# Kernel optimization log

Measured on AMD Instinct MI355X. Metric: run time of the kernel, lower is better.

The kernel has to match this reference:

```python
"""Hybrid streaming-encoder trunk: 4 interleaved layers (stick-breaking attention / S5 state space).

Each layer i (residual stream x: (BATCH, SEQ, D_MODEL)):
  x = x + 1/2 * SwiGLU(RMSNorm(x))                          macaron first half-step FFN
  h = RMSNorm(x); one combined input projection h @ W_in, columns split into
      [token-mixer head groups | memory-query heads]
  token mixer = mixer (i mod 2): 0 -> stick-breaking attention (12 heads x 128),
                                 1 -> S5 diagonal complex SSM (96 groups of 16 channels,
                                      64 complex states each) + GELU/GLU
  memory cross-attention: 4 heads x 128 into RMSNorm(mem), QK-norm, softmax over 256 tokens
  x = x + concat(token mixer out, memory out) @ W_out          single output projection
  x = x + 1/2 * SwiGLU(RMSNorm(x))                          macaron second half-step FFN
All temporal mixing is frame-causal (stick-breaking reads strictly earlier frames, the SSM
runs forward in time), which implies chunk-causality for chunks of CHUNK frames.
Inputs: x (BATCH, SEQ, D_MODEL), mem (BATCH, 256, D_MODEL), per-layer stacked weights.
Output: (BATCH, SEQ, D_MODEL).
"""
import math
import jax, jax.numpy as jnp
from jax import lax

D_MODEL = 2048
BATCH = 2
SEQ = 8192
DEPTH = 4

N_MEM = 256
N_MIXERS = 2
N_A = (DEPTH + 1) // 2
N_B = DEPTH // 2
HEAD_DIM = 128
MEM_W = D_MODEL // 4
MEM_HEADS = MEM_W // HEAD_DIM
TOK_W = D_MODEL - MEM_W
SB_HEADS = TOK_W // HEAD_DIM
SB_BLOCK = 128
S5_GROUP = 16
S5_GROUPS = TOK_W // S5_GROUP
S5_STATE = 64
FFN_DIM = 256 * math.ceil(8 * D_MODEL / 3 / 256)
EPS = 1e-6


def rms_norm(x, g):
    x32 = x.astype(jnp.float32)
    y = x32 * lax.rsqrt(jnp.mean(x32 * x32, axis=-1, keepdims=True) + EPS) * g.astype(jnp.float32)
    return y.astype(x.dtype)


def swiglu_ffn(h, w_gu, w_down):
    g, u = jnp.split(h @ w_gu, 2, axis=-1)
    return (jax.nn.silu(g) * u) @ w_down


def stick_breaking_attention(q, k, v):
    """q, k, v: (B, L, H, d). A[t,s] = sigmoid(z_ts) * prod_{s<j<t} (1 - sigmoid(z_tj)), s < t."""
    B, L, H, d = q.shape
    q, k, v = (a.transpose(0, 2, 1, 3) for a in (q, k, v))
    scale = 1.0 / math.sqrt(d)
    outs = []
    for qs in range(0, L, SB_BLOCK):
        qe = qs + SB_BLOCK
        z = jnp.einsum("bhqd,bhkd->bhqk", q[:, :, qs:qe], k[:, :, :qe]).astype(jnp.float32) * scale
        t_idx = qs + jnp.arange(SB_BLOCK)[:, None]
        s_idx = jnp.arange(qe)[None, :]
        before = s_idx < t_idx
        log_not = jnp.where(before, jax.nn.log_sigmoid(-z), 0.0)
        between = lax.cumsum(log_not, axis=3, reverse=True) - log_not
        w = jnp.where(before, jnp.exp(jax.nn.log_sigmoid(z) + between), 0.0)
        outs.append(jnp.einsum("bhqk,bhkd->bhqd", w.astype(v.dtype), v[:, :, :qe]))
    o = jnp.concatenate(outs, axis=2)
    return o.transpose(0, 2, 1, 3).reshape(B, L, H * d)


def _ssm_combine(left, right):
    a_l, b_l = left
    a_r, b_r = right
    return (a_r * a_l, a_r * b_l + b_r)


def s5_glu(u, log_dt, a_re, a_im, b_re, b_im, c_re, c_im, d_skip, w_glu):
    """u: (B, L, TOK_W). Grouped MIMO diagonal complex SSM with ZOH, then GELU + GLU."""
    B, L, _ = u.shape
    f32 = jnp.float32
    dt = jnp.exp(log_dt.astype(f32))[:, None]
    lam = lax.complex(a_re.astype(f32), a_im.astype(f32))
    a_bar = jnp.exp(lam * dt)
    b = lax.complex(b_re.astype(f32), b_im.astype(f32))
    b_bar = ((a_bar - 1.0) / lam)[..., None] * b
    c = lax.complex(c_re.astype(f32), c_im.astype(f32))
    uc = u.astype(f32).reshape(B, L, S5_GROUPS, S5_GROUP)
    bu = jnp.einsum("gnc,blgc->blgn", b_bar, uc.astype(jnp.complex64))
    a_elems = jnp.broadcast_to(a_bar[None, None], bu.shape)
    _, states = lax.associative_scan(_ssm_combine, (a_elems, bu), axis=1)
    y = jnp.einsum("gcn,blgn->blgc", c, states).real + d_skip.astype(f32).reshape(S5_GROUPS, S5_GROUP) * uc
    y = jax.nn.gelu(y.reshape(B, L, TOK_W))
    y = y * jax.nn.sigmoid(y @ w_glu.astype(f32))
    return y.astype(u.dtype)


def memory_cross_attention(q, mem_h, w_mem_kv, q_gain, k_gain):
    """q: (B, L, MEM_W) from the combined projection; mem_h: (B, M, D)."""
    B, L, _ = q.shape
    M = mem_h.shape[1]
    k, v = jnp.split(mem_h @ w_mem_kv, 2, axis=-1)
    q = rms_norm(q.reshape(B, L, MEM_HEADS, HEAD_DIM), q_gain)
    k = rms_norm(k.reshape(B, M, MEM_HEADS, HEAD_DIM), k_gain)
    v = v.reshape(B, M, MEM_HEADS, HEAD_DIM)
    s = jnp.einsum("blhd,bmhd->bhlm", q, k).astype(jnp.float32) / math.sqrt(HEAD_DIM)
    p = jax.nn.softmax(s, axis=-1).astype(v.dtype)
    o = jnp.einsum("bhlm,bmhd->blhd", p, v)
    return o.reshape(B, L, MEM_W)


def setup_inputs(seed: int = 0) -> dict:
    key = jax.random.key(seed)
    ks = jax.random.split(key, 32)
    f32 = jnp.float32

    def nrm(k, shape, fan_in):
        return jax.random.normal(k, shape, f32) * fan_in ** -0.5

    def gain(k, shape):
        return 1.0 + 0.02 * jax.random.normal(k, shape, f32)

    G, N, C = S5_GROUPS, S5_STATE, S5_GROUP
    return dict(
        x=jax.random.normal(ks[0], (BATCH, SEQ, D_MODEL), f32),
        mem=jax.random.normal(ks[1], (BATCH, N_MEM, D_MODEL), f32),
        ffn1_norm=gain(ks[2], (DEPTH, D_MODEL)),
        ffn1_w_gu=nrm(ks[3], (DEPTH, D_MODEL, 2 * FFN_DIM), D_MODEL),
        ffn1_w_down=nrm(ks[4], (DEPTH, FFN_DIM, D_MODEL), FFN_DIM),
        mix_norm=gain(ks[5], (DEPTH, D_MODEL)),
        mem_norm=gain(ks[6], (DEPTH, D_MODEL)),
        w_mem_kv=nrm(ks[7], (DEPTH, D_MODEL, 2 * MEM_W), D_MODEL),
        xq_norm=gain(ks[8], (DEPTH, HEAD_DIM)),
        xk_norm=gain(ks[9], (DEPTH, HEAD_DIM)),
        w_out=nrm(ks[10], (DEPTH, TOK_W + MEM_W, D_MODEL), TOK_W + MEM_W),
        ffn2_norm=gain(ks[11], (DEPTH, D_MODEL)),
        ffn2_w_gu=nrm(ks[12], (DEPTH, D_MODEL, 2 * FFN_DIM), D_MODEL),
        ffn2_w_down=nrm(ks[13], (DEPTH, FFN_DIM, D_MODEL), FFN_DIM),
        sb_w_in=nrm(ks[14], (N_A, D_MODEL, 3 * TOK_W + MEM_W), D_MODEL),
        s5_w_in=nrm(ks[15], (N_B, D_MODEL, TOK_W + MEM_W), D_MODEL),
        s5_log_dt=jax.random.uniform(ks[16], (N_B, G), f32, math.log(1e-3), math.log(1e-1)),
        s5_a_re=-0.5 + 0.01 * jax.random.normal(ks[17], (N_B, G, N), f32),
        s5_a_im=jnp.pi * jnp.arange(N, dtype=f32) + 0.01 * jax.random.normal(ks[18], (N_B, G, N), f32),
        s5_b_re=nrm(ks[19], (N_B, G, N, C), 2 * C),
        s5_b_im=nrm(ks[20], (N_B, G, N, C), 2 * C),
        s5_c_re=nrm(ks[21], (N_B, G, C, N), 2 * N),
        s5_c_im=nrm(ks[22], (N_B, G, C, N), 2 * N),
        s5_d=jax.random.normal(ks[23], (N_B, TOK_W), f32),
        s5_w_glu=nrm(ks[24], (N_B, TOK_W, TOK_W), TOK_W),
    )


def reference(x, mem, ffn1_norm, ffn1_w_gu, ffn1_w_down, mix_norm, mem_norm, w_mem_kv,
              xq_norm, xk_norm, w_out, ffn2_norm, ffn2_w_gu, ffn2_w_down, sb_w_in,
              s5_w_in, s5_log_dt, s5_a_re, s5_a_im, s5_b_re, s5_b_im, s5_c_re, s5_c_im,
              s5_d, s5_w_glu):
    B, L, _ = x.shape
    for i in range(DEPTH):
        x = x + 0.5 * swiglu_ffn(rms_norm(x, ffn1_norm[i]), ffn1_w_gu[i], ffn1_w_down[i])
        h = rms_norm(x, mix_norm[i])
        j = i // N_MIXERS
        if i % N_MIXERS == 0:
            q, k, v, q_mem = jnp.split(h @ sb_w_in[j], [TOK_W, 2 * TOK_W, 3 * TOK_W], axis=-1)
            shp = (B, L, SB_HEADS, HEAD_DIM)
            tok = stick_breaking_attention(q.reshape(shp), k.reshape(shp), v.reshape(shp))
        else:
            u, q_mem = jnp.split(h @ s5_w_in[j], [TOK_W], axis=-1)
            tok = s5_glu(u, s5_log_dt[j], s5_a_re[j], s5_a_im[j], s5_b_re[j], s5_b_im[j],
                         s5_c_re[j], s5_c_im[j], s5_d[j], s5_w_glu[j])
        mem_h = rms_norm(mem, mem_norm[i])
        cross = memory_cross_attention(q_mem, mem_h, w_mem_kv[i], xq_norm[i], xk_norm[i])
        x = x + jnp.concatenate([tok, cross], axis=-1) @ w_out[i]
        x = x + 0.5 * swiglu_ffn(rms_norm(x, ffn2_norm[i]), ffn2_w_gu[i], ffn2_w_down[i])
    return x
```

## Files before the change

kernel.hip:

```cpp
#include <hip/hip_runtime.h>
#include <cstdio>
#include <cstdint>

#define LAS __attribute__((address_space(3)))
#define GAS __attribute__((address_space(1)))
typedef unsigned short bf16;
typedef short bf16x8 __attribute__((ext_vector_type(8)));
typedef short bf16x4 __attribute__((ext_vector_type(4)));
typedef float f32x4 __attribute__((ext_vector_type(4)));
typedef float f32x2 __attribute__((ext_vector_type(2)));
typedef unsigned u32x4 __attribute__((ext_vector_type(4)));
typedef unsigned u32x2 __attribute__((ext_vector_type(2)));
typedef unsigned long long u64;
__device__ __forceinline__ float rss2f(u64 v) { return __builtin_fmaf((float)(unsigned)(v >> 32), 4096.0f, (float)(unsigned)v * (1.0f / 1048576.0f)); }

constexpr int BATCH = 2, SEQ = 8192, DM = 2048, DEPTH = 4, M = BATCH * SEQ;
constexpr int NMEM = 256, HD = 128, MEMW = 512, MEMHEADS = 4, TOKW = 1536, SBH = 12;
constexpr int FFN = 5632, S5G = 96, S5C = 16, S5N = 64;
constexpr int PROJ_SB = 3584;
constexpr int PROJ_S5 = 2048;
constexpr int S5T = 256, S5NC = SEQ / S5T, S5T_LOG2 = 8;
constexpr float EPS = 1e-6f;

constexpr size_t MiB = 1u << 20;
constexpr size_t WS_CTL = 0, CTL_ZERO_BYTES = 3 * MiB;
constexpr size_t WS_RSS = 1 * MiB;
constexpr size_t SZ_GU = (size_t)2 * FFN * DM * 2, SZ_DN = (size_t)DM * FFN * 2, SZ_OUT = (size_t)DM * DM * 2, SZ_KV = (size_t)1024 * DM * 2;
constexpr size_t SZ_INSB = (size_t)5120 * DM * 2, SZ_INS5 = (size_t)DM * DM * 2, SZ_GLU = (size_t)TOKW * TOKW * 2;
constexpr size_t WS_WGU1 = 3 * MiB;
constexpr size_t WS_WDN1 = WS_WGU1 + 4 * SZ_GU;
constexpr size_t WS_WGU2 = WS_WDN1 + 4 * SZ_DN;
constexpr size_t WS_WDN2 = WS_WGU2 + 4 * SZ_GU;
constexpr size_t WS_WOUT = WS_WDN2 + 4 * SZ_DN;
constexpr size_t WS_WKV = WS_WOUT + 4 * SZ_OUT;
constexpr size_t WS_WINSB = WS_WKV + 4 * SZ_KV;
constexpr size_t WS_WINS5 = WS_WINSB + 2 * SZ_INSB;
constexpr size_t WS_WGLU = WS_WINS5 + 2 * SZ_INS5;
constexpr size_t WS_XN = WS_WGLU + 2 * SZ_GLU;
constexpr size_t WS_ACT = WS_XN + (size_t)M * DM * 2;
constexpr size_t WS_PROJ = WS_ACT + (size_t)M * FFN * 2;
constexpr size_t WS_VT = WS_PROJ + (size_t)M * PROJ_SB * 2;
constexpr size_t WS_TOK = WS_VT + (size_t)TOKW * M * 2;
constexpr size_t WS_MEMH = WS_TOK + (size_t)M * DM * 2;
constexpr size_t WS_KVM = WS_MEMH + (size_t)4 * 512 * DM * 2;
constexpr size_t WS_KN = WS_KVM + (size_t)4 * 512 * 1024 * 2;
constexpr size_t WS_VTM = WS_KN + (size_t)4 * 2 * 4 * 256 * 128 * 2;
constexpr size_t WS_BBAR = WS_VTM + (size_t)4 * 2 * 4 * 256 * 128 * 2;
constexpr size_t WS_CCAT = WS_BBAR + (size_t)2 * 96 * 128 * 16 * 2;
constexpr size_t WS_ABAR = WS_CCAT + (size_t)2 * 96 * 16 * 128 * 2;
constexpr size_t WS_E = WS_ABAR + (size_t)2 * 96 * 64 * 16;
constexpr size_t WS_RK = WS_E + (size_t)2 * 96 * S5NC * 64 * 8;
constexpr size_t WS_END = WS_RK + (size_t)M * 4;
constexpr int CW_BAR = 4096;

constexpr int RING_BYTES = 131072;
constexpr int LDS_BYTES = 163840;
constexpr int LDSCTL_OFF = LDS_BYTES - 512, MISC_OFF = LDSCTL_OFF + 320;
constexpr int XK_ROWB = 256 + 16, XV_ROWB = 512 + 16, XV_OFF = 256 * XK_ROWB, X_STAGE_BYTES = XV_OFF + 128 * XV_ROWB;
static_assert(X_STAGE_BYTES <= LDSCTL_OFF, "cross-attention K/V image fits under the LDS control words");

namespace pg8 {
constexpr int BM = 256, BK = 64, HALF = 128, HTB = HALF * BK * 2, STAGE_BYTES = 8 * HTB, NXCD = 8, WGM = 8;
__host__ __device__ __forceinline__ int lds_byte(int r, int c) { const int st = (r >> 4) * 2 + (c >> 5), rr = r & 15, cc = c & 31, ob = rr * 64 + cc * 2; return st * 1024 + (ob ^ (((ob >> 9) & 1) << 5)); }
__host__ __device__ __forceinline__ void stage_rc(int b, int& R, int& C) { const int st = b / 1024, sb = b % 1024, swz = sb ^ (((sb >> 9) & 1) << 5); R = (st >> 1) * 16 + swz / 64; C = (st & 1) * 32 + (swz % 64) / 2; }
__host__ __device__ __forceinline__ int perm32(int rho) { const int n = rho >> 4, i = rho & 15; return 8 * (i >> 2) + 4 * n + (i & 3); }

struct Unit { int pm, pn, sel; };
struct TileOrder {
    int nM, nN, nwg;
    __device__ __forceinline__ void init(int Mr, int Nc) { nM = Mr / BM; nN = Nc / BM; nwg = nM * nN; }
    __device__ __forceinline__ void map(int L, int& pm, int& pn) const {
        int wgid = L; { const int q = nwg / NXCD, r = nwg % NXCD, xcd = wgid % NXCD, off = wgid / NXCD; wgid = (xcd < r ? xcd * (q + 1) : r * (q + 1) + (xcd - r) * q) + off; }
        const int nig = WGM * nN, gid = wgid / nig, fm = gid * WGM, gsz = (nM - fm) < WGM ? (nM - fm) : WGM;
        pm = fm + ((wgid % nig) % gsz); pn = (wgid % nig) / gsz;
    }
};
struct DualSched {
    TileOrder t1, t2; const char *A1, *B1, *A2, *B2; size_t tstep; int G, c;
    __device__ __forceinline__ bool next(int i, Unit& u) const {
        const int L = i * G + c;
        if (L < t1.nwg) { t1.map(L, u.pm, u.pn); u.sel = 0; return true; }
        if (L < t1.nwg + t2.nwg) { t2.map(L - t1.nwg, u.pm, u.pn); u.sel = 1; return true; }
        return false;
    }
    __device__ __forceinline__ const char* a_ptr(const Unit& u) const { return (u.sel ? A2 : A1) + (size_t)u.pm * tstep; }
    __device__ __forceinline__ const char* b_ptr(const Unit& u) const { return (u.sel ? B2 : B1) + (size_t)u.pn * tstep; }
};
struct KvSched {
    const char *A, *B; size_t tstep; int G, c;
    __device__ __forceinline__ bool next(int i, Unit& u) const { const int L = i * G + c; if (L >= 32) return false; const int layer = L >> 3; u.pm = 2 * layer + (L & 1); u.pn = 4 * layer + ((L >> 1) & 3); u.sel = 0; return true; }
    __device__ __forceinline__ const char* a_ptr(const Unit& u) const { return A + (size_t)u.pm * tstep; }
    __device__ __forceinline__ const char* b_ptr(const Unit& u) const { return B + (size_t)u.pn * tstep; }
};

__device__ __forceinline__ unsigned cvt_pk_bf16(float lo, float hi) { unsigned r; asm volatile("v_cvt_pk_bf16_f32 %0, %1, %2" : "=v"(r) : "v"(lo), "v"(hi)); return r; }
__device__ __forceinline__ float fexp(float x) { return __builtin_amdgcn_exp2f(x * 1.4426950408889634f); }
__device__ __forceinline__ float flog(float x) { return __builtin_amdgcn_logf(x) * 0.6931471805599453f; }
__device__ __forceinline__ float fsigmoid(float x) { return __builtin_amdgcn_rcpf(1.0f + fexp(-x)); }

struct EpiSwiGLU {
    static constexpr bool PERM = true;
    struct Pre { u64 rs[8]; };
    bf16* O; int ldc; const u64* rss;
    __device__ __forceinline__ void prefetch(Pre& p, const Unit& u, int wr, int fr) const {
        const GAS u64* r = (const GAS u64*)rss + u.pm * BM + wr * 64 + fr;
// ... 308 lines not shown
    for (int o = 1; o < 64; o <<= 1) v += __shfl_xor(v, o);
    return v;
}
__device__ __forceinline__ void transpose_item(const float* W, int K, int N, bf16* WT, int k0, int n0, int drow0, LAS float* scr, int lane, const float* gain = nullptr) {
    const int c = lane & 7, rq = lane >> 3;
    const GAS float* src = (const GAS float*)W + (size_t)(k0 + rq) * N + n0 + 4 * c;
    f32x4 v[8];
#pragma unroll
    for (int i = 0; i < 8; ++i) v[i] = *(const GAS f32x4*)(src + (size_t)(8 * i) * N);
    f32x4 g0 = (f32x4){1.f, 1.f, 1.f, 1.f}, g1 = g0;
    if (gain) { g0 = *(const GAS f32x4*)((const GAS float*)gain + k0 + 8 * c); g1 = *(const GAS f32x4*)((const GAS float*)gain + k0 + 8 * c + 4); }
#pragma unroll
    for (int i = 0; i < 8; ++i) { LAS float* d = scr + (8 * i + rq) * 33 + 4 * c; d[0] = v[i].x; d[1] = v[i].y; d[2] = v[i].z; d[3] = v[i].w; }
    LDS_WAIT(); asm volatile("" ::: "memory");
#pragma unroll
    for (int j = 0; j < 4; ++j) { const int n = rq + 8 * j; const LAS float* s = scr + (8 * c) * 33 + n;
        u32x4 o; o.x = pk2(s[0 * 33] * g0.x, s[1 * 33] * g0.y); o.y = pk2(s[2 * 33] * g0.z, s[3 * 33] * g0.w); o.z = pk2(s[4 * 33] * g1.x, s[5 * 33] * g1.y); o.w = pk2(s[6 * 33] * g1.z, s[7 * 33] * g1.w);
        *(GAS u32x4*)(WT + (size_t)(drow0 + n) * K + k0 + 8 * c) = o; }
    LDS_WAIT(); asm volatile("" ::: "memory");
}
__device__ __forceinline__ void rms_row_to_bf16(const float* xrow, const float* gain, bf16* orow, int lane) {
    const GAS f32x4* xr = (const GAS f32x4*)xrow + lane; const GAS f32x4* gr = (const GAS f32x4*)gain + lane;
    f32x4 v[8]; float s = 0.f;
#pragma unroll
    for (int j = 0; j < 8; ++j) { v[j] = xr[64 * j]; s += (v[j].x * v[j].x + v[j].y * v[j].y) + (v[j].z * v[j].z + v[j].w * v[j].w); }
    const float r = 1.0f / sqrtf(wave_sum(s) * (1.0f / DM) + EPS);
    GAS u32x2* o8 = (GAS u32x2*)orow + lane;
#pragma unroll
    for (int j = 0; j < 8; ++j) { const f32x4 g = gr[64 * j]; u32x2 w; w.x = pk2(v[j].x * r * g.x, v[j].y * r * g.y); w.y = pk2(v[j].z * r * g.z, v[j].w * r * g.w); o8[64 * j] = w; }
}

__device__ __forceinline__ double d_exp(double x) {
    const double k = __builtin_rint(x * 1.4426950408889634074); const double r = (x - k * 0.693147180369123816490) - k * 1.90821492927058770002e-10;
    double p = 1.0 / 6227020800.0;
    p = p * r + 1.0 / 479001600.0; p = p * r + 1.0 / 39916800.0; p = p * r + 1.0 / 3628800.0; p = p * r + 1.0 / 362880.0; p = p * r + 1.0 / 40320.0; p = p * r + 1.0 / 5040.0;
    p = p * r + 1.0 / 720.0; p = p * r + 1.0 / 120.0; p = p * r + 1.0 / 24.0; p = p * r + 1.0 / 6.0; p = p * r + 0.5; p = p * r + 1.0; p = p * r + 1.0;
    const long long ki = (long long)k; const double sc = __builtin_bit_cast(double, (unsigned long long)(ki + 1023) << 52);
    return p * sc;
}
__device__ __forceinline__ void d_sincos(double x, double& s, double& c) {
    const double k = __builtin_rint(x * 0.63661977236758134308); const double r = (x - k * 1.57079632673412561417) - k * 6.07710050650619224932e-11;
    const double r2 = r * r;
    double ps = -1.0 / 121645100408832000.0;
    ps = ps * r2 + 1.0 / 355687428096000.0; ps = ps * r2 - 1.0 / 1307674368000.0; ps = ps * r2 + 1.0 / 6227020800.0; ps = ps * r2 - 1.0 / 39916800.0; ps = ps * r2 + 1.0 / 362880.0;
    ps = ps * r2 - 1.0 / 5040.0; ps = ps * r2 + 1.0 / 120.0; ps = ps * r2 - 1.0 / 6.0; ps = ps * r2 + 1.0; ps = ps * r;
    double pc = 1.0 / 6402373705728000.0;
    pc = -pc; pc = pc * r2 + 1.0 / 20922789888000.0; pc = pc * r2 - 1.0 / 87178291200.0; pc = pc * r2 + 1.0 / 479001600.0; pc = pc * r2 - 1.0 / 3628800.0; pc = pc * r2 + 1.0 / 40320.0;
    pc = pc * r2 - 1.0 / 720.0; pc = pc * r2 + 1.0 / 24.0; pc = pc * r2 - 0.5; pc = pc * r2 + 1.0;
    const int q = ((int)k) & 3;
    s = (q == 0) ? ps : (q == 1) ? pc : (q == 2) ? -ps : -pc;
    c = (q == 0) ? pc : (q == 1) ? -ps : (q == 2) ? -pc : ps;
}

__device__ __forceinline__ void sb_attn_wave(const bf16* PROJ_, const bf16* VT_, bf16* TOK_, const float* rk_, int b, int h, int qt2, int lane, LAS unsigned char* stg) {
    const GAS bf16* PROJ = (const GAS bf16*)PROJ_; const GAS bf16* VT = (const GAS bf16*)VT_; GAS bf16* TOK = (GAS bf16*)TOK_;
    const GAS float* RK = (const GAS float*)rk_ + (size_t)b * SEQ;
    const int fr = lane & 15, fq = lane >> 4;
    const int t0 = qt2 * 32;
    const size_t rowbase = (size_t)b * SEQ;
    bf16x8 qf[2][4]; float scl[2]; int tq[2];
#pragma unroll
    for (int qi = 0; qi < 2; ++qi) { tq[qi] = t0 + 16 * qi + fr;
        const GAS bf16* qp = PROJ + (rowbase + tq[qi]) * PROJ_SB + h * HD + 8 * fq;
#pragma unroll
        for (int ks = 0; ks < 4; ++ks) qf[qi][ks] = *(const GAS bf16x8*)(qp + 32 * ks);
        scl[qi] = (0.08838834764831845f * 1.4426950408889634f) * RK[tq[qi]]; }
    f32x4 o[2][8];
#pragma unroll
    for (int qi = 0; qi < 2; ++qi)
#pragma unroll
        for (int dt = 0; dt < 8; ++dt) o[qi][dt] = (f32x4){0.f, 0.f, 0.f, 0.f};
    float C[2] = {0.f, 0.f};
    const GAS bf16* kbase = PROJ + (rowbase + 8 * (fr >> 2) + (fr & 3)) * PROJ_SB + TOKW + h * HD + 8 * fq;
    const GAS bf16* vbase = VT + (size_t)(h * HD + fr) * M + rowbase + 8 * fq;
#pragma unroll 1
    for (int kp = t0 >> 5; kp >= 0; --kp) {
        const int kb = kp * 32;
        f32x4 s[2][2];
#pragma unroll
        for (int qi = 0; qi < 2; ++qi) { s[qi][0] = (f32x4){0.f, 0.f, 0.f, 0.f}; s[qi][1] = (f32x4){0.f, 0.f, 0.f, 0.f}; }
        const GAS bf16* k0p = kbase + (size_t)kb * PROJ_SB; const GAS bf16* k1p = k0p + (size_t)4 * PROJ_SB;
#pragma unroll
        for (int ks = 0; ks < 4; ++ks) { const bf16x8 k0 = *(const GAS bf16x8*)(k0p + 32 * ks), k1 = *(const GAS bf16x8*)(k1p + 32 * ks);
#pragma unroll
            for (int qi = 0; qi < 2; ++qi) { s[qi][0] = mfma16(k0, qf[qi][ks], s[qi][0]); s[qi][1] = mfma16(k1, qf[qi][ks], s[qi][1]); } }
        bf16x8 vf[8];
#pragma unroll
        for (int dt = 0; dt < 8; ++dt) vf[dt] = *(const GAS bf16x8*)(vbase + (size_t)(16 * dt) * M + kb);
        float rk[2][4];
        { const f32x4 r0 = *(const GAS f32x4*)(RK + kb + 8 * fq), r1 = *(const GAS f32x4*)(RK + kb + 8 * fq + 4);
#pragma unroll
          for (int r = 0; r < 4; ++r) { rk[0][r] = r0[r]; rk[1][r] = r1[r]; } }
#pragma unroll
        for (int qi = 0; qi < 2; ++qi) {
            float ln[2][4], zz[2][4]; bool valid[2][4];
#pragma unroll
            for (int T = 0; T < 2; ++T)
#pragma unroll
                for (int r = 0; r < 4; ++r) { const float z = s[qi][T][r] * scl[qi] * rk[T][r]; valid[T][r] = (kb + 8 * fq + 4 * T + r) < tq[qi];
                    const float e = __builtin_amdgcn_exp2f(-fabsf(z)); const float sp = fmaxf(z, 0.f) + __builtin_amdgcn_logf(1.0f + e);
                    ln[T][r] = valid[T][r] ? -sp : 0.f; zz[T][r] = z; }
            float suf[2][4], tot[2];
#pragma unroll
            for (int T = 0; T < 2; ++T) { suf[T][3] = 0.f; suf[T][2] = ln[T][3]; suf[T][1] = ln[T][3] + ln[T][2]; suf[T][0] = suf[T][1] + ln[T][1]; tot[T] = suf[T][0] + ln[T][0]; }
            const float lt = tot[0] + tot[1];
            const float t1 = __shfl_down(lt, 16), t2 = __shfl_down(lt, 32), t3 = __shfl_down(lt, 48);
            const float higher = (fq < 3 ? t1 : 0.f) + (fq < 2 ? t2 : 0.f) + (fq < 1 ? t3 : 0.f);
            float ta = lt + __shfl_xor(lt, 16); ta += __shfl_xor(ta, 32);
            const float base1 = C[qi] + higher, base0 = base1 + tot[1];
            float w[2][4];
#pragma unroll
            for (int r = 0; r < 4; ++r) { w[0][r] = valid[0][r] ? __builtin_amdgcn_exp2f(zz[0][r] + ln[0][r] + base0 + suf[0][r]) * rk[0][r] : 0.f;
                                          w[1][r] = valid[1][r] ? __builtin_amdgcn_exp2f(zz[1][r] + ln[1][r] + base1 + suf[1][r]) * rk[1][r] : 0.f; }
            C[qi] += ta;
            union { bf16x8 v; unsigned u[4]; } pf;
            pf.u[0] = cvt_pk_bf16(w[0][0], w[0][1]); pf.u[1] = cvt_pk_bf16(w[0][2], w[0][3]); pf.u[2] = cvt_pk_bf16(w[1][0], w[1][1]); pf.u[3] = cvt_pk_bf16(w[1][2], w[1][3]);
#pragma unroll
            for (int dt = 0; dt < 8; ++dt) o[qi][dt] = mfma16(vf[dt], pf.v, o[qi][dt]);
        }
        if (__all(C[0] < -57.70780163555854f && C[1] < -57.70780163555854f)) break;
    }
#pragma unroll
    for (int qi = 0; qi < 2; ++qi) { LAS unsigned char* sp = stg + (16 * qi + fr) * 272 + 8 * fq;
#pragma unroll
        for (int dt = 0; dt < 8; ++dt) { u32x2 w; w.x = cvt_pk_bf16(o[qi][dt][0], o[qi][dt][1]); w.y = cvt_pk_bf16(o[qi][dt][2], o[qi][dt][3]); *(LAS u32x2*)(sp + 32 * dt) = w; } }
    {
        u32x4 w[8];
#pragma unroll
        for (int i = 0; i < 8; ++i) w[i] = *(LAS u32x4*)(stg + (4 * i + fq) * 272 + 16 * fr);
        GAS bf16* op = TOK + (rowbase + t0 + fq) * DM + h * HD + 8 * fr;
#pragma unroll
        for (int i = 0; i < 8; ++i) *(GAS u32x4*)(op + (size_t)(4 * i) * DM) = w[i];
    }
}

__device__ __forceinline__ void cross_attn_wave(const bf16* PROJ_, int ldp, int qoff, LAS unsigned char* lds, bf16* TOK_, const u64* rss_, int b, int hm, int qt2, int lane) {
    const GAS bf16* PROJ = (const GAS bf16*)PROJ_; GAS bf16* TOK = (GAS bf16*)TOK_;
    const int fr = lane & 15, fq = lane >> 4;
    bf16x8 qf[2][4]; float rq[2]; size_t row[2];
#pragma unroll
    for (int qi = 0; qi < 2; ++qi) { row[qi] = (size_t)b * SEQ + qt2 * 32 + 16 * qi + fr; float ss = 0.f;
        const GAS bf16* qp = PROJ + row[qi] * ldp + qoff + hm * HD + 8 * fq;
#pragma unroll
        for (int ks = 0; ks < 4; ++ks) { qf[qi][ks] = *(const GAS bf16x8*)(qp + 32 * ks);
#pragma unroll
// ... 67 lines not shown
    bf16x8 ufn = *(const GAS bf16x8*)(up + 8 * (fq & 1)); bf16x4 u4n = *(const GAS bf16x4*)(up + 4 * fq); u64 rsn = RS[0];
    bf16x8 bb[8];
#pragma unroll
    for (int mt = 0; mt < 8; ++mt) { const bf16x8 t = *(const GAS bf16x8*)(Bbar + ((size_t)g * 128 + 16 * mt + fr) * 16 + 8 * (fq & 1)); bb[mt] = (fq < 2) ? t : zero8; }
    const f32x4 ab = *(const GAS f32x4*)(ABAR + ((size_t)g * 64 + lane) * 4);
    bf16x8 cc[4]; f32x4 dv = (f32x4){0.f, 0.f, 0.f, 0.f};
    if (PASS == 1) {
#pragma unroll
        for (int ks = 0; ks < 4; ++ks) cc[ks] = *(const GAS bf16x8*)(Ccat + ((size_t)g * 16 + fr) * 128 + 32 * ks + 8 * fq);
        dv = *(const GAS f32x4*)(dskip + g * 16 + 4 * fq);
    }
    float sre = 0.f, sim = 0.f;
    const f32x2 a00 = (f32x2){ab[0], ab[0]}, a11 = (f32x2){-ab[1], ab[1]};
    GAS float* Ebg = E + ((size_t)(b * S5G + g) * S5NC) * 128;
    if (PASS == 1) {
        int jc = 0;
#pragma unroll 1
        for (; jc + 8 <= c; jc += 8) { f32x2 e[8];
#pragma unroll
            for (int k = 0; k < 8; ++k) e[k] = *(const GAS f32x2*)(Ebg + (size_t)(jc + k) * 128 + 2 * lane);
#pragma unroll
            for (int k = 0; k < 8; ++k) { const float nre = ab[2] * sre - ab[3] * sim + e[k].x, nim = ab[2] * sim + ab[3] * sre + e[k].y; sre = nre; sim = nim; } }
#pragma unroll 1
        for (; jc < c; ++jc) { const f32x2 e = *(const GAS f32x2*)(Ebg + (size_t)jc * 128 + 2 * lane);
            const float nre = ab[2] * sre - ab[3] * sim + e.x, nim = ab[2] * sim + ab[3] * sre + e.y; sre = nre; sim = nim; }
    }
#pragma unroll 1
    for (int sb = 0; sb < S5T / 16; ++sb) {
          const bf16x8 uf = ufn; const bf16x4 u4 = u4n; const float rt = __builtin_amdgcn_rsqf(rss2f(rsn) * (1.0f / DM) + EPS);
        if (sb < S5T / 16 - 1) { const GAS bf16* un = up + (size_t)(sb + 1) * 16 * PROJ_S5;
            ufn = *(const GAS bf16x8*)(un + 8 * (fq & 1)); u4n = *(const GAS bf16x4*)(un + 4 * fq); rsn = RS[(sb + 1) * 16]; }
#pragma unroll
        for (int mt = 0; mt < 8; ++mt) { const f32x4 bu = mfma16(bb[mt], uf, (f32x4){0.f, 0.f, 0.f, 0.f}) * rt;
            *(LAS f32x4*)(BUs + fr * 132 + 16 * mt + 4 * fq) = bu; }
        LDS_WAIT(); asm volatile("" ::: "memory");
        f32x2 bt[16];
#pragma unroll
        for (int t = 0; t < 16; ++t) bt[t] = *(const LAS f32x2*)(BUs + t * 132 + 2 * lane);
        LDS_WAIT(); asm volatile("" ::: "memory");
        f32x2 sv = (f32x2){sre, sim};
#pragma unroll
        for (int t = 0; t < 16; ++t) {
            f32x2 tt, s2;
            asm("v_pk_fma_f32 %0, %1, %2, %3" : "=v"(tt) : "v"(a00), "v"(sv), "v"(bt[t]));
            asm("v_pk_fma_f32 %0, %1, %2, %3 op_sel:[0,1,0] op_sel_hi:[1,0,1]" : "=v"(s2) : "v"(a11), "v"(sv), "v"(tt));
            sv = s2;
            if (PASS == 1) *(LAS unsigned*)(Ss + t * 136 + 2 * lane) = cvt_pk_bf16(sv.x, sv.y); }
        sre = sv.x; sim = sv.y;
        if (PASS == 1) {
            LDS_WAIT(); asm volatile("" ::: "memory");
            f32x4 y = (f32x4){0.f, 0.f, 0.f, 0.f};
#pragma unroll
            for (int ks = 0; ks < 4; ++ks) { const bf16x8 sf = *(const LAS bf16x8*)(Ss + fr * 136 + 32 * ks + 8 * fq); y = mfma16(cc[ks], sf, y); }
            float ov[4];
#pragma unroll
            for (int r = 0; r < 4; ++r) { const float v = y[r] + dv[r] * (bf2f((unsigned short)u4[r]) * rt);
                const float uu = 0.7978845608028654f * (v + 0.044715f * v * v * v); ov[r] = v * fsigmoid(2.0f * uu); }
            u32x2 w; w.x = cvt_pk_bf16(ov[0], ov[1]); w.y = cvt_pk_bf16(ov[2], ov[3]);
            *(GAS u32x2*)(Y + (row0 + sb * 16 + fr) * TOKW + g * 16 + 4 * fq) = w;
        }
        LDS_WAIT(); asm volatile("" ::: "memory");
        __builtin_amdgcn_sched_barrier(0);
        asm volatile("" : "+v"(ufn), "+v"(u4n), "+v"(rsn));
    }
    if (PASS == 0) *(GAS f32x2*)(Ebg + (size_t)c * 128 + 2 * lane) = (f32x2){sre, sim};
}

__device__ __forceinline__ void s5_pass0_wave(const bf16* PROJ_, const bf16* Bbar_, const float* ABAR_, float* E_, const u64* rss_, int b, int g, int c, LAS unsigned char* wl, int lane) {
    const GAS bf16* PROJ = (const GAS bf16*)PROJ_; const GAS bf16* Bbar = (const GAS bf16*)Bbar_; const GAS float* ABAR = (const GAS float*)ABAR_; GAS float* E = (GAS float*)E_;
    const int fr = lane & 15, fq = lane >> 4;
    const bf16x8 zero8 = (bf16x8){0, 0, 0, 0, 0, 0, 0, 0};
    const size_t row0 = (size_t)b * SEQ + (size_t)c * S5T;
    const GAS bf16* up = PROJ + (row0 + fr) * PROJ_S5 + g * 16 + 8 * (fq & 1);
    bf16x8 ufn[4];
#pragma unroll
    for (int i = 0; i < 4; ++i) ufn[i] = *(const GAS bf16x8*)(up + (size_t)i * 16 * PROJ_S5);
    LAS float* rtl = (LAS float*)wl;
    {
        const GAS u64* RS = (const GAS u64*)rss_ + row0 + 4 * lane;
        const u64 r0 = RS[0], r1 = RS[1], r2 = RS[2], r3 = RS[3];
        f32x4 rv; rv[0] = __builtin_amdgcn_rsqf(rss2f(r0) * (1.0f / DM) + EPS); rv[1] = __builtin_amdgcn_rsqf(rss2f(r1) * (1.0f / DM) + EPS);
        rv[2] = __builtin_amdgcn_rsqf(rss2f(r2) * (1.0f / DM) + EPS); rv[3] = __builtin_amdgcn_rsqf(rss2f(r3) * (1.0f / DM) + EPS);
        *(LAS f32x4*)(rtl + 4 * lane) = rv;
    }
    bf16x8 bre[4], bim[4];
    float are[4], aim[4], gre[4], gim[4];
#pragma unroll
    for (int j = 0; j < 4; ++j) { const GAS bf16* bp = Bbar + ((size_t)g * 128 + 2 * (16 * j + fr)) * 16 + 8 * (fq & 1);
        const bf16x8 t0 = *(const GAS bf16x8*)bp, t1 = *(const GAS bf16x8*)(bp + 16); bre[j] = (fq < 2) ? t0 : zero8; bim[j] = (fq < 2) ? t1 : zero8;
        const f32x2 a = *(const GAS f32x2*)(ABAR + ((size_t)g * 64 + 16 * j + fr) * 4);
        are[j] = a.x; aim[j] = a.y;
        const float a2r = a.x * a.x - a.y * a.y, a2i = 2.0f * a.x * a.y;
        const float a4r = a2r * a2r - a2i * a2i, a4i = 2.0f * a2r * a2i;
        const float a8r = a4r * a4r - a4i * a4i, a8i = 2.0f * a4r * a4i;
        const float a12r = a8r * a4r - a8i * a4i, a12i = a8r * a4i + a8i * a4r;
        gre[j] = a12r * a.x - a12i * a.y; gim[j] = a12r * a.y + a12i * a.x; }
    float Rre[4] = {0.f, 0.f, 0.f, 0.f}, Rim[4] = {0.f, 0.f, 0.f, 0.f};
    LDS_WAIT(); asm volatile("" ::: "memory");
#pragma unroll 1
    for (int h = 0; h < S5T / 64; ++h) {
      bf16x8 ufc[4];
#pragma unroll
      for (int i = 0; i < 4; ++i) ufc[i] = ufn[i];
      if (h < S5T / 64 - 1) {
#pragma unroll
          for (int i = 0; i < 4; ++i) ufn[i] = *(const GAS bf16x8*)(up + (size_t)((h + 1) * 4 + i) * 16 * PROJ_S5); }
#pragma unroll
      for (int i = 0; i < 4; ++i) { const int sb = h * 4 + i;
        const bf16x8 uf = ufc[i];
        const f32x4 rt = *(const LAS f32x4*)(rtl + 16 * sb + 4 * fq);
#pragma unroll
// ... 169 lines not shown
#pragma unroll
                for (int j = 0; j < 8; ++j) { const f32x4 v = xr[64 * j]; s += (v.x * v.x + v.y * v.y) + (v.z * v.z + v.w * v.w); u32x2 w; w.x = pk2(v.x, v.y); w.y = pk2(v.z, v.w); o8[64 * j] = w; }
                s = wave_sum(s); if (lane == 0) ((GAS u64*)P_RSS)[m] = (u64)(s * 1048576.0f + 0.5f);
            }
        }
    }
    GRID_BAR();
    {
        PHASE_VARS
#pragma unroll 1
        for (int rr = gw; rr < 4 * 512; rr += NGW) {
            const int layer = rr >> 9, b = (rr >> 8) & 1, m = rr & 255;
            const GAS bf16* kvrow = (const GAS bf16*)P_KVM + (size_t)rr * 1024;
            const int hm = lane >> 4, d0 = (lane & 15) * 8;
            const bf16x8 kv = *(const GAS bf16x8*)(kvrow + lane * 8); const bf16x8 vv = *(const GAS bf16x8*)(kvrow + 512 + lane * 8);
            float kf[8], ss = 0.f;
#pragma unroll
            for (int j = 0; j < 8; ++j) { kf[j] = bf2f((unsigned short)kv[j]); ss += kf[j] * kf[j]; }
            ss += __shfl_xor(ss, 1); ss += __shfl_xor(ss, 2); ss += __shfl_xor(ss, 4); ss += __shfl_xor(ss, 8);
            const float rk = 1.0f / sqrtf(ss * (1.0f / HD) + EPS);
            const GAS float* kg = (const GAS float*)args.in[I_XKN] + layer * HD + d0; const GAS float* qg = (const GAS float*)args.in[I_XQN] + layer * HD + d0;
            u32x4 w; unsigned wv[4];
#pragma unroll
            for (int j = 0; j < 4; ++j) wv[j] = pk2(kf[2 * j] * rk * kg[2 * j] * qg[2 * j], kf[2 * j + 1] * rk * kg[2 * j + 1] * qg[2 * j + 1]);
            w.x = wv[0]; w.y = wv[1]; w.z = wv[2]; w.w = wv[3];
            *(GAS u32x4*)((GAS bf16*)P_KN + ((size_t)((layer * 2 + b) * 4 + hm) * NMEM + m) * HD + d0) = w;
            GAS bf16* vt = (GAS bf16*)P_VTM + ((size_t)((layer * 2 + b) * 4 + hm) * HD + d0) * NMEM + m;
#pragma unroll
            for (int j = 0; j < 8; ++j) vt[(size_t)j * NMEM] = (bf16)vv[j];
        }
    }

#pragma unroll 1
    for (int layer = 0; layer < DEPTH; ++layer) {
        const int jj = layer >> 1; const bool is_sb = (layer & 1) == 0;
#pragma unroll 1
        for (int half = 0; half < 2; ++half) {
            const int cslot = 3 * layer + 2 * half;
            { PHASE_VARS
              pg8::DualSched S; S.t1.init(M, 2 * FFN); S.t2.init(0, 0); S.A1 = (const char*)P_XN; S.B1 = (const char*)((half ? P_WGU2 : P_WGU1) + (size_t)layer * 2 * FFN * DM); S.A2 = S.A1; S.B2 = S.B1;
              S.tstep = (size_t)256 * DM * 2; S.G = G; S.c = bx;
              pg8::EpiSwiGLU E{P_ACT, FFN, P_RSS + (size_t)cslot * M};
              pg8::gemm_phase<pg8::EpiSwiGLU, pg8::DualSched, true, true>(lds, DM, S, E, ptid); }
            GRID_BAR();
            { PHASE_VARS
              pg8::DualSched S; S.t1.init(M, DM); S.t2.init(0, 0); S.A1 = (const char*)P_ACT; S.B1 = (const char*)((half ? P_WDN2 : P_WDN1) + (size_t)layer * DM * FFN); S.A2 = S.A1; S.B2 = S.B1;
              S.tstep = (size_t)256 * FFN * 2; S.G = G; S.c = bx;
              const bool lastu = (layer == DEPTH - 1 && half == 1);
              pg8::EpiResid E{P_XN, DM, 0.5f, P_RSS + (size_t)(cslot + 1) * M, lastu ? out : nullptr};
              pg8::gemm_phase<pg8::EpiResid, pg8::DualSched, true, true>(lds, FFN, S, E, ptid); }
            GRID_BAR();
            if (half == 0) {
                { PHASE_VARS
                  { GAS float* rkp = (GAS float*)(ws + WS_RK); const GAS u64* rs = (const GAS u64*)(P_RSS + (size_t)(cslot + 1) * M);
#pragma unroll 1
                    for (int t = bx * 512 + ptid; t < M; t += G * 512) rkp[t] = __builtin_amdgcn_rsqf(rss2f(rs[t]) * (1.0f / DM) + EPS); }
                  pg8::DualSched S; S.tstep = (size_t)256 * DM * 2; S.G = G; S.c = bx;
                  pg8::EpiBf16 E{P_PROJ, is_sb ? PROJ_SB : PROJ_S5, P_VT, M, 0x7fffffff};
                  if (is_sb) { const bf16* W = P_WINSB + (size_t)jj * 5120 * DM; S.t1.init(M, PROJ_SB); S.t2.init(TOKW, M);
                      S.A1 = (const char*)P_XN; S.B1 = (const char*)W; S.A2 = (const char*)(W + (size_t)PROJ_SB * DM); S.B2 = (const char*)P_XN; }
                  else { S.t1.init(M, PROJ_S5); S.t2.init(0, 0); S.A1 = (const char*)P_XN; S.B1 = (const char*)(P_WINS5 + (size_t)jj * DM * DM); S.A2 = S.A1; S.B2 = S.B1; }
                  pg8::gemm_phase<pg8::EpiBf16, pg8::DualSched, true, true>(lds, DM, S, E, ptid); }
                GRID_BAR();
                if (is_sb) {
                    { PHASE_VARS
                      const bf16* KNl = P_KN + (size_t)layer * 2 * 4 * NMEM * HD; const bf16* VTMl = P_VTM + (size_t)layer * 2 * 4 * HD * NMEM;
                      constexpr int NSB = BATCH * SBH * (SEQ / 32);
#pragma unroll 1
                      for (int u = gw; u < NSB; u += NGW) { const int qt = u % (SEQ / 32), bh = u / (SEQ / 32); sb_attn_wave(P_PROJ, P_VT, P_TOK, (const float*)(ws + WS_RK), bh / SBH, bh % SBH, qt, lane, lds + wave * 8704); }
                      cross_attn_phase(P_PROJ, PROJ_SB, 2 * TOKW, KNl, VTMl, P_TOK, P_RSS + (size_t)(cslot + 1) * M, lds, vcu, G, ptid, wave, lane); }
                    GRID_BAR();
                } else {
                    constexpr int NS5 = BATCH * S5G * S5NC, NCR = BATCH * MEMHEADS * (SEQ / 32);
                    { PHASE_VARS
                      const bf16* KNl = P_KN + (size_t)layer * 2 * 4 * NMEM * HD; const bf16* VTMl = P_VTM + (size_t)layer * 2 * 4 * HD * NMEM;
                      const bf16* Bb = P_BBAR + (size_t)jj * S5G * 128 * 16; const bf16* Cc = P_CCAT + (size_t)jj * S5G * 16 * 128; const float* Ab = P_ABAR + (size_t)jj * S5G * 64 * 4;
                      const float* dsk = args.in[I_S5D] + (size_t)jj * TOKW;
                      LAS unsigned char* wl = lds + wave * S5_LDS_WAVE;
#pragma unroll 1
                      for (int u = gw; u < NS5; u += NGW) { const int c = u / (BATCH * S5G), bg = u % (BATCH * S5G); s5_pass0_wave(P_PROJ, Bb, Ab, P_EB, P_RSS + (size_t)(cslot + 1) * M, bg / S5G, bg % S5G, c, wl, lane); }
                      cross_attn_phase(P_PROJ, PROJ_S5, TOKW, KNl, VTMl, P_TOK, P_RSS + (size_t)(cslot + 1) * M, lds, vcu, G, ptid, wave, lane); }
                    GRID_BAR();
                    { PHASE_VARS
                      const bf16* Bb = P_BBAR + (size_t)jj * S5G * 128 * 16; const bf16* Cc = P_CCAT + (size_t)jj * S5G * 16 * 128; const float* Ab = P_ABAR + (size_t)jj * S5G * 64 * 4;
                      const float* dsk = args.in[I_S5D] + (size_t)jj * TOKW;
                      LAS unsigned char* wl = lds + wave * S5_LDS_WAVE;
#pragma unroll 1
                      for (int u = gw; u < NS5; u += NGW) { const int c = u / (BATCH * S5G), bg = u % (BATCH * S5G); s5_wave<1>(P_PROJ, Bb, Cc, Ab, dsk, P_EB, P_YB, P_RSS + (size_t)(cslot + 1) * M, bg / S5G, bg % S5G, c, wl, lane); } }
                    GRID_BAR();
                    { PHASE_VARS
                      pg8::DualSched S; S.t1.init(M, TOKW); S.t2.init(0, 0); S.A1 = (const char*)P_YB; S.B1 = (const char*)(P_WGLU + (size_t)jj * TOKW * TOKW); S.A2 = S.A1; S.B2 = S.B1;
                      S.tstep = (size_t)256 * TOKW * 2; S.G = G; S.c = bx;
                      pg8::EpiGLU E{P_YB, TOKW, P_TOK, DM};
                      pg8::gemm_phase<pg8::EpiGLU, pg8::DualSched, true, true>(lds, TOKW, S, E, ptid); }
                    GRID_BAR();
                }
                { PHASE_VARS
                  pg8::DualSched S; S.t1.init(M, DM); S.t2.init(0, 0); S.A1 = (const char*)P_TOK; S.B1 = (const char*)(P_WOUT + (size_t)layer * DM * DM); S.A2 = S.A1; S.B2 = S.B1;
                  S.tstep = (size_t)256 * DM * 2; S.G = G; S.c = bx;
                  pg8::EpiResid E{P_XN, DM, 1.0f, P_RSS + (size_t)(cslot + 2) * M, nullptr};
                  pg8::gemm_phase<pg8::EpiResid, pg8::DualSched, true, true>(lds, DM, S, E, ptid); }
                GRID_BAR();
            }
        }
    }
}

extern "C" void kernel_launch(void* const* d_in, const int* in_sizes, int n_in, void* d_out, int out_size, void* d_ws, size_t ws_size, hipStream_t stream) {
    static int grid = 0;
    if (grid == 0) {
        if (n_in != 25 || in_sizes[0] != M * DM || out_size != M * DM || ws_size < WS_END) {
            fprintf(stderr, "kernel_launch: shape/workspace mismatch: n_in %d in0 %d out %d ws %zu (need %zu)\n", n_in, n_in > 0 ? in_sizes[0] : -1, out_size, ws_size, (size_t)WS_END); grid = -1; return; }
        int dev = 0, cus = 0, per_cu = 0;
        if (hipGetDevice(&dev) != hipSuccess || hipDeviceGetAttribute(&cus, hipDeviceAttributeMultiprocessorCount, dev) != hipSuccess) { fprintf(stderr, "kernel_launch: device query failed\n"); grid = -1; return; }
        if (hipFuncSetAttribute((const void*)fwd, hipFuncAttributeMaxDynamicSharedMemorySize, LDS_BYTES) != hipSuccess) { fprintf(stderr, "kernel_launch: hipFuncSetAttribute failed\n"); grid = -1; return; }
        if (hipOccupancyMaxActiveBlocksPerMultiprocessor(&per_cu, (const void*)fwd, 512, LDS_BYTES) != hipSuccess || per_cu < 1)
            fprintf(stderr, "kernel_launch: note: occupancy query reports %d workgroups per CU\n", per_cu);
        (void)hipGetLastError();
        grid = cus;
    }
    if (grid < 0) return;
    if (hipMemsetAsync((char*)d_ws + WS_CTL, 0, CTL_ZERO_BYTES, stream) != hipSuccess) { fprintf(stderr, "kernel_launch: memset failed\n"); return; }
// ... 8 lines not shown
```

Measured before the change: 9.760 ms.

## Recompute per-row RMS scale inline in stick-breaking attention; fuse S5 GELU math

Drops the precomputed per-row reciprocal-RMS buffer and its fill loop in the input-projection phase. Stick-breaking attention now reads the raw 64-bit sum-of-squares and computes rsqrt inside its inner key loop. This saves a pass and a workspace array but adds rsqrt and conversion work on every key block. Separately, the S5 GELU epilogue is rewritten as packed f32x2 arithmetic with exp2 and rcp intrinsics instead of a sigmoid helper.

```diff
diff --git a/kernel.hip b/kernel.hip
--- a/kernel.hip
+++ b/kernel.hip
@@ -49,8 +49,7 @@
 constexpr size_t WS_CCAT = WS_BBAR + (size_t)2 * 96 * 128 * 16 * 2;
 constexpr size_t WS_ABAR = WS_CCAT + (size_t)2 * 96 * 16 * 128 * 2;
 constexpr size_t WS_E = WS_ABAR + (size_t)2 * 96 * 64 * 16;
-constexpr size_t WS_RK = WS_E + (size_t)2 * 96 * S5NC * 64 * 8;
-constexpr size_t WS_END = WS_RK + (size_t)M * 4;
+constexpr size_t WS_END = WS_E + (size_t)2 * 96 * S5NC * 64 * 8;
 constexpr int CW_BAR = 4096;
 
 constexpr int RING_BYTES = 131072;
@@ -465,9 +464,9 @@
     c = (q == 0) ? pc : (q == 1) ? -ps : (q == 2) ? -pc : ps;
 }
 
-__device__ __forceinline__ void sb_attn_wave(const bf16* PROJ_, const bf16* VT_, bf16* TOK_, const float* rk_, int b, int h, int qt2, int lane, LAS unsigned char* stg) {
+__device__ __forceinline__ void sb_attn_wave(const bf16* PROJ_, const bf16* VT_, bf16* TOK_, const u64* rss_, int b, int h, int qt2, int lane, LAS unsigned char* stg) {
     const GAS bf16* PROJ = (const GAS bf16*)PROJ_; const GAS bf16* VT = (const GAS bf16*)VT_; GAS bf16* TOK = (GAS bf16*)TOK_;
-    const GAS float* RK = (const GAS float*)rk_ + (size_t)b * SEQ;
+    const GAS u64* RS = (const GAS u64*)rss_ + (size_t)b * SEQ;
     const int fr = lane & 15, fq = lane >> 4;
     const int t0 = qt2 * 32;
     const size_t rowbase = (size_t)b * SEQ;
@@ -477,7 +476,7 @@
         const GAS bf16* qp = PROJ + (rowbase + tq[qi]) * PROJ_SB + h * HD + 8 * fq;
 #pragma unroll
         for (int ks = 0; ks < 4; ++ks) qf[qi][ks] = *(const GAS bf16x8*)(qp + 32 * ks);
-        scl[qi] = (0.08838834764831845f * 1.4426950408889634f) * RK[tq[qi]]; }
+        scl[qi] = (0.08838834764831845f * 1.4426950408889634f) * __builtin_amdgcn_rsqf(rss2f(RS[tq[qi]]) * (1.0f / DM) + EPS); }
     f32x4 o[2][8];
 #pragma unroll
     for (int qi = 0; qi < 2; ++qi)
@@ -501,9 +500,10 @@
 #pragma unroll
         for (int dt = 0; dt < 8; ++dt) vf[dt] = *(const GAS bf16x8*)(vbase + (size_t)(16 * dt) * M + kb);
         float rk[2][4];
-        { const f32x4 r0 = *(const GAS f32x4*)(RK + kb + 8 * fq), r1 = *(const GAS f32x4*)(RK + kb + 8 * fq + 4);
-#pragma unroll
-          for (int r = 0; r < 4; ++r) { rk[0][r] = r0[r]; rk[1][r] = r1[r]; } }
+#pragma unroll
+        for (int T = 0; T < 2; ++T)
+#pragma unroll
+            for (int r = 0; r < 4; ++r) rk[T][r] = __builtin_amdgcn_rsqf(rss2f(RS[kb + 8 * fq + 4 * T + r]) * (1.0f / DM) + EPS);
 #pragma unroll
         for (int qi = 0; qi < 2; ++qi) {
             float ln[2][4], zz[2][4]; bool valid[2][4];
@@ -677,11 +677,19 @@
             f32x4 y = (f32x4){0.f, 0.f, 0.f, 0.f};
 #pragma unroll
             for (int ks = 0; ks < 4; ++ks) { const bf16x8 sf = *(const LAS bf16x8*)(Ss + fr * 136 + 32 * ks + 8 * fq); y = mfma16(cc[ks], sf, y); }
-            float ov[4];
-#pragma unroll
-            for (int r = 0; r < 4; ++r) { const float v = y[r] + dv[r] * (bf2f((unsigned short)u4[r]) * rt);
-                const float uu = 0.7978845608028654f * (v + 0.044715f * v * v * v); ov[r] = v * fsigmoid(2.0f * uu); }
-            u32x2 w; w.x = cvt_pk_bf16(ov[0], ov[1]); w.y = cvt_pk_bf16(ov[2], ov[3]);
+            f32x2 v2[2], e2[2];
+#pragma unroll
+            for (int q = 0; q < 2; ++q) { const f32x2 uu = (f32x2){bf2f((unsigned short)u4[2 * q]), bf2f((unsigned short)u4[2 * q + 1])} * rt;
+                v2[q] = (f32x2){y[2 * q], y[2 * q + 1]} + (f32x2){dv[2 * q], dv[2 * q + 1]} * uu;
+                const f32x2 vv = v2[q] * v2[q]; e2[q] = (v2[q] * (-2.0f * 0.7978845608028654f * 1.4426950408889634f)) * (vv * 0.044715f + 1.0f); }
+#pragma unroll
+            for (int q = 0; q < 2; ++q) { e2[q].x = __builtin_amdgcn_exp2f(e2[q].x); e2[q].y = __builtin_amdgcn_exp2f(e2[q].y); }
+#pragma unroll
+            for (int q = 0; q < 2; ++q) e2[q] = e2[q] + 1.0f;
+#pragma unroll
+            for (int q = 0; q < 2; ++q) { e2[q].x = __builtin_amdgcn_rcpf(e2[q].x); e2[q].y = __builtin_amdgcn_rcpf(e2[q].y); }
+            const f32x2 o0 = v2[0] * e2[0], o1 = v2[1] * e2[1];
+            u32x2 w; w.x = cvt_pk_bf16(o0.x, o0.y); w.y = cvt_pk_bf16(o1.x, o1.y);
             *(GAS u32x2*)(Y + (row0 + sb * 16 + fr) * TOKW + g * 16 + 4 * fq) = w;
         }
         LDS_WAIT(); asm volatile("" ::: "memory");
@@ -957,9 +965,6 @@
             GRID_BAR();
             if (half == 0) {
                 { PHASE_VARS
-                  { GAS float* rkp = (GAS float*)(ws + WS_RK); const GAS u64* rs = (const GAS u64*)(P_RSS + (size_t)(cslot + 1) * M);
-#pragma unroll 1
-                    for (int t = bx * 512 + ptid; t < M; t += G * 512) rkp[t] = __builtin_amdgcn_rsqf(rss2f(rs[t]) * (1.0f / DM) + EPS); }
                   pg8::DualSched S; S.tstep = (size_t)256 * DM * 2; S.G = G; S.c = bx;
                   pg8::EpiBf16 E{P_PROJ, is_sb ? PROJ_SB : PROJ_S5, P_VT, M, 0x7fffffff};
                   if (is_sb) { const bf16* W = P_WINSB + (size_t)jj * 5120 * DM; S.t1.init(M, PROJ_SB); S.t2.init(TOKW, M);
@@ -972,7 +977,7 @@
                       const bf16* KNl = P_KN + (size_t)layer * 2 * 4 * NMEM * HD; const bf16* VTMl = P_VTM + (size_t)layer * 2 * 4 * HD * NMEM;
                       constexpr int NSB = BATCH * SBH * (SEQ / 32);
 #pragma unroll 1
-                      for (int u = gw; u < NSB; u += NGW) { const int qt = u % (SEQ / 32), bh = u / (SEQ / 32); sb_attn_wave(P_PROJ, P_VT, P_TOK, (const float*)(ws + WS_RK), bh / SBH, bh % SBH, qt, lane, lds + wave * 8704); }
+                      for (int u = gw; u < NSB; u += NGW) { const int qt = u % (SEQ / 32), bh = u / (SEQ / 32); sb_attn_wave(P_PROJ, P_VT, P_TOK, P_RSS + (size_t)(cslot + 1) * M, bh / SBH, bh % SBH, qt, lane, lds + wave * 8704); }
                       cross_attn_phase(P_PROJ, PROJ_SB, 2 * TOKW, KNl, VTMl, P_TOK, P_RSS + (size_t)(cslot + 1) * M, lds, vcu, G, ptid, wave, lane); }
                     GRID_BAR();
                 } else {
```

Measured after the change: 9.711 ms, median of 2. No clear change (-0.5%).
